# Kernel optimization log

Measured on AMD Instinct MI355X. Metric: run time of the kernel, lower is better.

The kernel has to match this reference:

```python
import math
import jax, jax.numpy as jnp
from jax import lax
import numpy as np

D_MODEL = 1024
BATCH = 8
SEQ = 8192
DEPTH = 2

CTX_LEN = 256
GRID_W = 64
EPS = 1e-6
ROPE_BASE = 10000.0
Q_BLOCK = 128
f32 = jnp.float32

H_A = 4
DH_A = 64
DV_A = 2 * DH_A
A_W = H_A * DV_A
H_B = 4
DH_B = 128
B_W = H_B * DH_B
GDN_CHUNK = 64
CONV_K = 5
H_C = 8
DH_C = 128
WIN_R = 8
WIN_C = 16
MIX_ODD = H_C * DH_C

MIX_EVEN = A_W + B_W
EVEN_IN = 3 * A_W + 4 * B_W + 4 * H_B
EVEN_CUTS = [A_W, 2 * A_W, 3 * A_W, 3 * A_W + 3 * B_W, 3 * A_W + 4 * B_W]
FF_HIDDEN = ((8 * D_MODEL // 3 + 255) // 256) * 256
N_EVEN = (DEPTH + 1) // 2
N_ODD = DEPTH // 2


def rms_norm(x, gain):
    xf = x.astype(f32)
    y = xf * lax.rsqrt(jnp.mean(xf * xf, axis=-1, keepdims=True) + EPS)
    return (y * gain.astype(f32)).astype(x.dtype)


def l2_norm(x):
    return x * lax.rsqrt(jnp.sum(x * x, axis=-1, keepdims=True) + EPS)


def heads(t, n):
    b, l, _ = t.shape
    return t.reshape(b, l, n, -1).transpose(0, 2, 1, 3)


def merge_heads(t):
    b, h, l, d = t.shape
    return t.transpose(0, 2, 1, 3).reshape(b, l, h * d)


def axial_rope(l, dim):
    n_freq = dim // 4
    inv = ROPE_BASE ** (-jnp.arange(n_freq, dtype=f32) / n_freq)
    t = jnp.arange(l)
    row = (t // GRID_W).astype(f32)
    col = (t % GRID_W).astype(f32)
    ang = jnp.concatenate([row[:, None] * inv, col[:, None] * inv], axis=-1)
    return jnp.cos(ang), jnp.sin(ang)


def apply_rope(x, cos, sin):
    xf = x.astype(f32).reshape(*x.shape[:-1], x.shape[-1] // 2, 2)
    x0, x1 = xf[..., 0], xf[..., 1]
    out = jnp.stack([x0 * cos - x1 * sin, x0 * sin + x1 * cos], axis=-1)
    return out.reshape(x.shape).astype(x.dtype)


def softmax_attention(q, k, v):
    s = jnp.einsum('bhqd,bhkd->bhqk', q, k).astype(f32) * (q.shape[-1] ** -0.5)
    return jnp.einsum('bhqk,bhkd->bhqd', jax.nn.softmax(s, axis=-1).astype(v.dtype), v)


def over_query_blocks(fn, qs):
    b, h, l, _ = qs[0].shape
    nb = l // Q_BLOCK
    blocked = tuple(jnp.moveaxis(t.reshape(b, h, nb, Q_BLOCK, t.shape[-1]), 2, 0) for t in qs)
    out = lax.map(lambda qq: fn(*qq), blocked)
    return jnp.moveaxis(out, 0, 2).reshape(b, h, l, out.shape[-1])


def diff_core(q1, q2, k1, k2, v, lam):
    scale = DH_A ** -0.5
    p1 = jax.nn.softmax(jnp.einsum('bhqd,bhkd->bhqk', q1, k1).astype(f32) * scale, axis=-1)
    p2 = jax.nn.softmax(jnp.einsum('bhqd,bhkd->bhqk', q2, k2).astype(f32) * scale, axis=-1)
    return jnp.einsum('bhqk,bhkd->bhqd', (p1 - lam * p2).astype(v.dtype), v)


def diff_attention(q, k, v, qc, kc, vc, qk_gain, lam_vec, subln, lam_init, cos, sin, ctx_out):
    lv = lam_vec.astype(f32)
    lam = jnp.exp(jnp.sum(lv[0] * lv[1])) - jnp.exp(jnp.sum(lv[2] * lv[3])) + lam_init

    def split_maps(t, gain, rope):
        t = heads(t, H_A)
        b, h, l, _ = t.shape
        t = rms_norm(t.reshape(b, h, l, 2, DH_A), gain)
        t1, t2 = t[..., 0, :], t[..., 1, :]
        if rope:
            t1, t2 = apply_rope(t1, cos, sin), apply_rope(t2, cos, sin)
        return t1, t2

    q1, q2 = split_maps(q, qk_gain[0], True)
    k1, k2 = split_maps(k, qk_gain[1], True)
    k1c, k2c = split_maps(kc, qk_gain[1], False)
    vh, vch = heads(v, H_A), heads(vc, H_A)
    k1a = jnp.concatenate([k1c, k1], axis=2)
    k2a = jnp.concatenate([k2c, k2], axis=2)
    va = jnp.concatenate([vch, vh], axis=2)
    o = over_query_blocks(lambda a, b_: diff_core(a, b_, k1a, k2a, va, lam), (q1, q2))

    def post(t):
        return merge_heads(rms_norm(t, subln) * (1.0 - lam_init))

    oc = None
    if ctx_out:
        q1c, q2c = split_maps(qc, qk_gain[0], False)
        oc = post(diff_core(q1c, q2c, k1c, k2c, vch, lam))
    return post(o), oc


def short_conv(t, w):
    c = t.shape[-1]
    y = lax.conv_general_dilated(t, w[:, None, :].astype(t.dtype), window_strides=(1,),
                                 padding=[(CONV_K // 2, CONV_K // 2)],
                                 dimension_numbers=('NWC', 'WIO', 'NWC'), feature_group_count=c)
    return jax.nn.silu(y)


def gdn_inputs(qkv, gates, conv_w, a_log, dt_bias):
    y = short_conv(qkv, conv_w).astype(f32)
    q, k, v = jnp.split(y, 3, axis=-1)
    q = l2_norm(heads(q, H_B)) * (DH_B ** -0.5)
    k = l2_norm(heads(k, H_B))
    v = heads(v, H_B)
    b, l, _ = gates.shape
    g = gates.astype(f32).transpose(0, 2, 1)
    beta = jax.nn.sigmoid(g[:, :2 * H_B]).reshape(b, 2, H_B, l)
    a = g[:, 2 * H_B:].reshape(b, 2, H_B, l)
    log_alpha = -jnp.exp(a_log.astype(f32))[None, :, :, None] * jax.nn.softplus(a + dt_bias.astype(f32)[None, :, :, None])
    return q, k, v, log_alpha, beta


def gated_delta_chunked(q, k, v, log_a, beta, s0):
    b, h, l, dk = q.shape
    dv = v.shape[-1]
    n = l // GDN_CHUNK
    rs = lambda t: t.reshape(b, h, n, GDN_CHUNK, *t.shape[3:])
    q, k, v, log_a, beta = rs(q), rs(k), rs(v), rs(log_a), rs(beta)
    g = jnp.cumsum(log_a, axis=-1)
    idx = jnp.arange(GDN_CHUNK)
    causal = idx[:, None] >= idx[None, :]
    strict = idx[:, None] > idx[None, :]
    decay = jnp.exp(jnp.where(causal, g[..., :, None] - g[..., None, :], -jnp.inf))
    kk = jnp.einsum('bhncd,bhnsd->bhncs', k, k)
    lmat = jnp.where(strict, beta[..., :, None] * decay * kk, 0.0)
    rhs = jnp.concatenate([beta[..., None] * v, (beta * jnp.exp(g))[..., None] * k], axis=-1)
    sol = lax.linalg.triangular_solve(jnp.eye(GDN_CHUNK, dtype=f32) + lmat, rhs,
                                      left_side=True, lower=True, unit_diagonal=True)
    u0, w = sol[..., :dv], sol[..., dv:]
    aqk = jnp.einsum('bhncd,bhnsd->bhncs', q, k) * decay
    qg = q * jnp.exp(g)[..., None]
    kg = k * jnp.exp(g[..., -1:] - g)[..., None]
    gl = jnp.exp(g[..., -1])

    def step(s, inp):
        u0_c, w_c, aqk_c, qg_c, kg_c, gl_c = inp
        u = u0_c - w_c @ s
        o = qg_c @ s + aqk_c @ u
        s = gl_c[..., None, None] * s + jnp.swapaxes(kg_c, -1, -2) @ u
        return s, o

    xs = tuple(jnp.moveaxis(t, 2, 0) for t in (u0, w, aqk, qg, kg, gl))
    s_fin, o = lax.scan(step, s0, xs)
    return jnp.moveaxis(o, 0, 2).reshape(b, h, l, dv), s_fin


def bidirectional_delta(lat, ctx):
    q, k, v, la, be = lat
    qc, kc, vc, lac, bec = ctx
    s0 = jnp.zeros((q.shape[0], H_B, DH_B, DH_B), f32)
    fl = lambda t: jnp.flip(t, axis=2)
    oc_f, s_f = gated_delta_chunked(qc, kc, vc, lac[:, 0], bec[:, 0], s0)
    oc_b, s_b = gated_delta_chunked(fl(qc), fl(kc), fl(vc), fl(lac[:, 1]), fl(bec[:, 1]), s0)
    o_f, _ = gated_delta_chunked(q, k, v, la[:, 0], be[:, 0], s_f)
    o_b, _ = gated_delta_chunked(fl(q), fl(k), fl(v), fl(la[:, 1]), fl(be[:, 1]), s_b)
    return o_f + fl(o_b), oc_f + fl(oc_b)


def gated_deltanet(qkv, gate, gates, qkv_c, gate_c, gates_c, conv_w, a_log, dt_bias, gain, ctx_out):
    lat = gdn_inputs(qkv, gates, conv_w, a_log, dt_bias)
    ctxi = gdn_inputs(qkv_c, gates_c, conv_w, a_log, dt_bias)
    o_lat, o_ctx = bidirectional_delta(lat, ctxi)

    def post(o, gg):
        b, l, _ = gg.shape
        o = rms_norm(o.transpose(0, 2, 1, 3), gain) * jax.nn.silu(gg.astype(f32).reshape(b, l, H_B, DH_B))
        return o.reshape(b, l, B_W).astype(gg.dtype)

    return post(o_lat, gate), (post(o_ctx, gate_c) if ctx_out else None)


def even_mixer(h, hc, w_in, w_out, qk_gain, lam_vec, subln, lam_init, conv_w, a_log, dt_bias,
               gdn_gain, cos, sin, ctx_out):
    qa, ka, va, qkv_b, g_b, gates_b = jnp.split(h @ w_in, EVEN_CUTS, axis=-1)
    qac, kac, vac, qkv_bc, g_bc, gates_bc = jnp.split(hc @ w_in, EVEN_CUTS, axis=-1)
    a_lat, a_ctx = diff_attention(qa, ka, va, qac, kac, vac, qk_gain, lam_vec, subln, lam_init,
                                  cos, sin, ctx_out)
    b_lat, b_ctx = gated_deltanet(qkv_b, g_b, gates_b, qkv_bc, g_bc, gates_bc, conv_w, a_log,
                                  dt_bias, gdn_gain, ctx_out)
    out = jnp.concatenate([a_lat, b_lat], axis=-1) @ w_out
    out_c = jnp.concatenate([a_ctx, b_ctx], axis=-1) @ w_out if ctx_out else None
    return out, out_c


def neighbourhood_attention(q, k, v, k_ctx, v_ctx, rpb):
    b, h, l, d = q.shape
    rows = l // GRID_W
    wr = min(WIN_R, rows)
    scale = d ** -0.5
    grid = lambda t: t.reshape(b, h, rows, GRID_W, d)
    qg, kg, vg = grid(q), grid(k), grid(v)
    cols = np.arange(GRID_W)
    c_start = np.clip(cols - WIN_C // 2, 0, GRID_W - WIN_C)
    col_mask = (cols[None, :] >= c_start[:, None]) & (cols[None, :] < c_start[:, None] + WIN_C)
    dc_idx = np.clip(cols[None, :] - cols[:, None] + WIN_C - 1, 0, 2 * WIN_C - 2)
    rpb_c = rpb[:, :, dc_idx]

    def row_block(r):
        r_start = jnp.clip(r - wr // 2, 0, rows - wr)
        q_r = lax.dynamic_index_in_dim(qg, r, axis=2, keepdims=False)
        k_b = lax.dynamic_slice_in_dim(kg, r_start, wr, axis=2)
        v_b = lax.dynamic_slice_in_dim(vg, r_start, wr, axis=2)
        dr_idx = r_start + jnp.arange(wr) - r + WIN_R - 1
        bias = jnp.take(rpb_c, dr_idx, axis=1).transpose(0, 2, 1, 3)
        s_lat = jnp.einsum('bhqd,bhrkd->bhqrk', q_r, k_b).astype(f32) * scale + bias.astype(f32)
        s_lat = jnp.where(col_mask[:, None, :], s_lat, -jnp.inf).reshape(b, h, GRID_W, wr * GRID_W)
        s_ctx = jnp.einsum('bhqd,bhkd->bhqk', q_r, k_ctx).astype(f32) * scale
        p = jax.nn.softmax(jnp.concatenate([s_lat, s_ctx], axis=-1), axis=-1).astype(v.dtype)
        p_lat = p[..., :wr * GRID_W].reshape(b, h, GRID_W, wr, GRID_W)
        return (jnp.einsum('bhqrk,bhrkd->bhqd', p_lat, v_b)
                + jnp.einsum('bhqk,bhkd->bhqd', p[..., wr * GRID_W:], v_ctx))

    out = lax.map(row_block, jnp.arange(rows))
    return jnp.moveaxis(out, 0, 2).reshape(b, h, l, d)


def odd_mixer(h, hc, w_in, w_out, qk_gain, rpb, ctx_out):
    q, k, v = jnp.split(h @ w_in, 3, axis=-1)
    kc, vc = jnp.split(hc @ w_in[:, MIX_ODD:], 2, axis=-1)
    q, k, v = rms_norm(heads(q, H_C), qk_gain[0]), rms_norm(heads(k, H_C), qk_gain[1]), heads(v, H_C)
    kc, vc = rms_norm(heads(kc, H_C), qk_gain[1]), heads(vc, H_C)
    out = merge_heads(neighbourhood_attention(q, k, v, kc, vc, rpb)) @ w_out
    out_c = None
    if ctx_out:
# ... rest of the reference not shown
```

## Files before the change

kernel.hip:

```cpp
#include <hip/hip_runtime.h>
#include <hip/hip_cooperative_groups.h>
#include <cstdio>
#include <cstdint>
namespace cg = cooperative_groups;

#define LAS __attribute__((address_space(3)))
typedef unsigned short bf16_t;
typedef short bf16x8 __attribute__((ext_vector_type(8)));
typedef short s16x4 __attribute__((ext_vector_type(4)));
typedef float f32x4 __attribute__((ext_vector_type(4)));
typedef float f32x16 __attribute__((ext_vector_type(16)));
typedef unsigned u32x4 __attribute__((ext_vector_type(4)));
typedef unsigned u32x2 __attribute__((ext_vector_type(2)));

#ifndef N_LAUNCH_MODE
#define N_LAUNCH_MODE 1
#endif

constexpr int DM = 1024, NLAT = 65536, NCTX = 2048, MTOT = NLAT + NCTX, SEQ = 8192, CTXL = 256, FF = 2816;
constexpr int EV_N = 3600, EV_NP = 3840, OD_N = 3072;
constexpr int NCHUNKP = 64 * 132;
constexpr int NTHREADS = 512;
constexpr int LDS_BYTES = 135168 + 16;

constexpr size_t al256(size_t x) { return (x + 255) / 256 * 256; }
constexpr size_t WS_W_EVIN = 0;
constexpr size_t WS_W_EVOUT = WS_W_EVIN + al256((size_t)EV_NP * DM * 2);
constexpr size_t WS_W_ODIN = WS_W_EVOUT + al256((size_t)DM * DM * 2);
constexpr size_t WS_W_ODOUT = WS_W_ODIN + al256((size_t)OD_N * DM * 2);
constexpr size_t WS_W_FFIN = WS_W_ODOUT + al256((size_t)DM * DM * 2);
constexpr size_t WS_W_FFOUT = WS_W_FFIN + al256((size_t)2 * 2 * FF * DM * 2);
constexpr size_t WS_MOD = WS_W_FFOUT + al256((size_t)2 * DM * FF * 2);
constexpr size_t WS_H = WS_MOD + al256((size_t)2 * 9 * 6144 * 4);
constexpr size_t WS_PROJ = WS_H + al256((size_t)MTOT * DM * 2);
constexpr size_t WS_MIX = WS_PROJ + al256((size_t)MTOT * EV_NP * 2);
constexpr size_t WS_T = WS_MIX + al256((size_t)MTOT * DM * 2);
constexpr size_t WS_AQK = WS_T + al256((size_t)NCHUNKP * 4096 * 2);
constexpr size_t WS_GV = WS_AQK + al256((size_t)NCHUNKP * 4096 * 2);
constexpr size_t WS_BV = WS_GV + al256((size_t)NCHUNKP * 64 * 4);
constexpr size_t WS_EL = WS_BV + al256((size_t)NCHUNKP * 64 * 4);
constexpr size_t WS_GATES = WS_EL + al256((size_t)NCHUNKP * 64 * 4);
constexpr size_t WS_CTXRES = WS_GATES + al256((size_t)MTOT * 16 * 4);
constexpr size_t WS_BAR = WS_CTXRES + al256((size_t)NCTX * DM * 4);
constexpr size_t WS_END = WS_BAR + 16384;

struct Params {
    const float *x, *c, *ctx, *c_ctx, *ada_w, *ada_b, *norm_mix, *norm_ffn, *ffn_w_in, *ffn_w_out, *even_w_in, *even_w_out,
        *diff_qk_gain, *diff_lambda, *diff_subln, *gdn_conv, *gdn_a_log, *gdn_dt_bias, *gdn_norm, *odd_w_in, *odd_w_out, *na_qk_gain, *na_rpb;
    float* out; unsigned char* ws; int ph_lo, ph_hi;
};

__device__ __forceinline__ float bf2f(bf16_t b) { return __uint_as_float(((unsigned)b) << 16); }
__device__ __forceinline__ bf16_t f2bf(float f) { unsigned u = __float_as_uint(f); u += 0x7FFFu + ((u >> 16) & 1u); return (bf16_t)(u >> 16); }
__device__ __forceinline__ unsigned cvtpk(float lo, float hi) { unsigned r; asm volatile("v_cvt_pk_bf16_f32 %0, %1, %2" : "=v"(r) : "v"(lo), "v"(hi)); return r; }
__device__ __forceinline__ float siluf(float v) { return v / (1.f + __expf(-v)); }
__device__ __forceinline__ void unpack8(bf16x8 v, float* f) {
#pragma unroll
    for (int i = 0; i < 8; ++i) f[i] = bf2f((bf16_t)v[i]);
}
__device__ __forceinline__ bf16x8 pack8(const float* f) {
    u32x4 w = {cvtpk(f[0], f[1]), cvtpk(f[2], f[3]), cvtpk(f[4], f[5]), cvtpk(f[6], f[7])};
    return *reinterpret_cast<bf16x8*>(&w);
}

namespace pg8 {
constexpr int BM = 256, BK = 64, HALF = 128, HTB = HALF * BK * 2, STAGE_BYTES = 8 * HTB, NXCD = 8, WGM = 8;
__host__ __device__ __forceinline__ int lds_byte(int r, int c) { const int st = (r >> 4) * 2 + (c >> 5), rr = r & 15, cc = c & 31, ob = rr * 64 + cc * 2; return st * 1024 + (ob ^ (((ob >> 9) & 1) << 5)); }
__host__ __device__ __forceinline__ void stage_rc(int b, int& R, int& C) { const int st = b / 1024, sb = b % 1024, swz = sb ^ (((sb >> 9) & 1) << 5); R = (st >> 1) * 16 + swz / 64; C = (st & 1) * 32 + (swz % 64) / 2; }
__host__ __device__ __forceinline__ int perm32(int rho) { const int n = rho >> 4, i = rho & 15; return 8 * (i >> 2) + 4 * n + (i & 3); }
struct Unit { int pm, pn; };
struct Gemm { const bf16_t* A; const bf16_t* Bt; int M, N, K; };
struct StaticOrder {
    int nM, nN, nwg, G, c;
    __device__ void init(int M, int N, int G_, int c_) { nM = M / BM; nN = N / BM; nwg = nM * nN; G = G_; c = c_; }
    __device__ bool next(int i, Unit& u) const {
        const long L = (long)i * G + c; if (L >= nwg) return false;
        int wgid = (int)L; { const int q = nwg / NXCD, r = nwg % NXCD, xcd = wgid % NXCD, off = wgid / NXCD; wgid = (xcd < r ? xcd * (q + 1) : r * (q + 1) + (xcd - r) * q) + off; }
// ... 239 lines not shown
            *(unsigned*)(dst + (size_t)(n0 + nn) * K + k0 + k2) = cvtpk(tl[k2 * 65 + nn], tl[(k2 + 1) * 65 + nn]); }
        __syncthreads();
    }
}

__device__ __forceinline__ void norm_phase(const Params& p, const float* xlat, const float* xctx, int l, int which, int nrows) {
    const int lane = threadIdx.x & 63, wid = threadIdx.x >> 6;
    bf16_t* h = (bf16_t*)(p.ws + WS_H);
    const float* mod = (const float*)(p.ws + WS_MOD) + (size_t)l * 9 * 6144;
    const float* gain = (which ? p.norm_ffn : p.norm_mix) + l * 1024;
    const int shoff = which ? 3072 : 0, scoff = which ? 4096 : 1024;
    for (int row = blockIdx.x * 8 + wid; row < nrows; row += gridDim.x * 8) {
        const bool lat = row < NLAT;
        const float* src = lat ? xlat + (size_t)row * DM : xctx + (size_t)(row - NLAT) * DM;
        const float* mr = mod + (size_t)(lat ? (row >> 13) : 8) * 6144;
        f32x4 v[4]; float ss = 0.f;
#pragma unroll
        for (int i = 0; i < 4; ++i) { v[i] = *(const f32x4*)(src + lane * 4 + 256 * i); ss += v[i][0] * v[i][0] + v[i][1] * v[i][1] + v[i][2] * v[i][2] + v[i][3] * v[i][3]; }
#pragma unroll
        for (int o = 1; o < 64; o <<= 1) ss += __shfl_xor(ss, o);
        const float rstd = rsqrtf(ss * (1.f / 1024.f) + 1e-6f);
#pragma unroll
        for (int i = 0; i < 4; ++i) { const int c0 = lane * 4 + 256 * i;
            const f32x4 g = *(const f32x4*)(gain + c0), s1 = *(const f32x4*)(mr + scoff + c0), sh = *(const f32x4*)(mr + shoff + c0);
            float y[4];
#pragma unroll
            for (int j = 0; j < 4; ++j) y[j] = v[i][j] * rstd * g[j] * (1.f + s1[j]) + sh[j];
            u32x2 w; w.x = cvtpk(y[0], y[1]); w.y = cvtpk(y[2], y[3]);
            *(u32x2*)(h + (size_t)row * DM + c0) = w; }
    }
}

__device__ __forceinline__ void prep0_phase(const Params& p) {
    const int lane = threadIdx.x & 63, wid = threadIdx.x >> 6;
    bf16_t* proj = (bf16_t*)(p.ws + WS_PROJ);
    bf16_t* qkvp = (bf16_t*)p.out;
    float* gbuf = (float*)(p.ws + WS_GATES);
    const int dsub = (lane & 7) * 8;
    const bool isrow = (lane & 7) < 4;
    float inv[4];
#pragma unroll
    for (int i = 0; i < 4; ++i) { const int pp = (lane & 7) * 4 + i; inv[i] = powf(10000.f, -(float)(pp & 15) / 16.f); }
    for (int row = blockIdx.x * 8 + wid; row < MTOT; row += gridDim.x * 8) {
        const bool lat = row < NLAT; const int t = lat ? (row & 8191) : ((row - NLAT) & 255); const int len = lat ? SEQ : CTXL;
        bf16_t* P = proj + (size_t)row * EV_NP;
        float cs[4], sn[4];
        if (lat) {
#pragma unroll
            for (int i = 0; i < 4; ++i) { const float ang = (isrow ? (float)(t >> 6) : (float)(t & 63)) * inv[i]; cs[i] = cosf(ang); sn[i] = sinf(ang); }
        } else {
#pragma unroll
            for (int i = 0; i < 4; ++i) { cs[i] = 1.f; sn[i] = 0.f; }
        }
#pragma unroll
        for (int which = 0; which < 2; ++which) {
            float v[8]; unpack8(*(const bf16x8*)(P + which * 512 + lane * 8), v);
            float ss = 0.f;
#pragma unroll
            for (int i = 0; i < 8; ++i) ss += v[i] * v[i];
            ss += __shfl_xor(ss, 1); ss += __shfl_xor(ss, 2); ss += __shfl_xor(ss, 4);
            const float rstd = rsqrtf(ss * (1.f / 64.f) + 1e-6f);
#pragma unroll
            for (int i = 0; i < 8; ++i) v[i] = v[i] * rstd * p.diff_qk_gain[which * 64 + dsub + i];
#pragma unroll
            for (int i = 0; i < 4; ++i) { const float x0 = v[2 * i], x1 = v[2 * i + 1]; v[2 * i] = x0 * cs[i] - x1 * sn[i]; v[2 * i + 1] = x0 * sn[i] + x1 * cs[i]; }
            if (which == 0) {
#pragma unroll
                for (int i = 0; i < 8; ++i) v[i] *= 0.125f * 1.4426950408889634f;
            }
            *(bf16x8*)(P + which * 512 + lane * 8) = pack8(v);
        }
#pragma unroll
        for (int i = 0; i < 3; ++i) {
            const int c0 = i * 512 + lane * 8;
            float y[8];
#pragma unroll
            for (int e = 0; e < 8; ++e) y[e] = 0.f;
#pragma unroll
            for (int j = 0; j < 5; ++j) { const int tt = t + j - 2;
                if (tt >= 0 && tt < len) { float xv[8]; unpack8(*(const bf16x8*)(proj + (size_t)(row + j - 2) * EV_NP + 1536 + c0), xv);
                    const f32x4 w0 = *(const f32x4*)(p.gdn_conv + j * 1536 + c0), w1 = *(const f32x4*)(p.gdn_conv + j * 1536 + c0 + 4);
#pragma unroll
                    for (int e = 0; e < 4; ++e) { y[e] += w0[e] * xv[e]; y[4 + e] += w1[e] * xv[4 + e]; } } }
#pragma unroll
            for (int e = 0; e < 8; ++e) y[e] = y[e] / (1.f + expf(-y[e]));
            if (i < 2) { float ss = 0.f;
#pragma unroll
                for (int e = 0; e < 8; ++e) ss += y[e] * y[e];
                ss += __shfl_xor(ss, 1); ss += __shfl_xor(ss, 2); ss += __shfl_xor(ss, 4); ss += __shfl_xor(ss, 8);
                const float s = rsqrtf(ss + 1e-6f) * (i == 0 ? 0.08838834764831845f : 1.f);
#pragma unroll
                for (int e = 0; e < 8; ++e) y[e] *= s; }
            *(bf16x8*)(qkvp + (size_t)row * 1536 + c0) = pack8(y);
        }
        if (lane < 16) { const float gv = bf2f(P[3584 + lane]); float o;
            if (lane < 8) o = 1.f / (1.f + expf(-gv));
            else { const float z = gv + p.gdn_dt_bias[lane - 8]; const float sp = z > 20.f ? z : log1pf(expf(z)); o = -expf(p.gdn_a_log[lane - 8]) * sp; }
            gbuf[(size_t)row * 16 + lane] = o; }
    }
}

__device__ __forceinline__ int gdn_row(int b, int pc, int tau, int dir) {
    const int tt = dir ? 63 - tau : tau;
    return pc < 4 ? NLAT + b * CTXL + pc * 64 + tt : b * SEQ + (pc - 4) * 64 + tt;
}
__device__ __forceinline__ void gdn_pre_phase(const Params& p, unsigned char* lds) {
    const int lane = threadIdx.x & 63, wid = threadIdx.x >> 6;
    float* Lw = (float*)(lds + wid * 16896);
    float* gs = Lw + 4096; float* bs = gs + 64;
    const bf16_t* qkvp = (const bf16_t*)p.out;
    const float* gbuf = (const float*)(p.ws + WS_GATES);
    bf16_t* Tb = (bf16_t*)(p.ws + WS_T); bf16_t* Ab = (bf16_t*)(p.ws + WS_AQK);
    float* gv = (float*)(p.ws + WS_GV); float* bv = (float*)(p.ws + WS_BV);
    const int lane0 = lane;
    for (int cp = blockIdx.x * 8 + wid; cp < NCHUNKP; cp += gridDim.x * 8) {
        int lane = lane0; asm volatile("" : "+v"(lane));
        const int r32 = lane & 31, hi = lane >> 5;
        const int pc = cp % 132, ch = cp / 132, dir = ch & 1, h = (ch >> 1) & 3, b = ch >> 3;
        { const int R = gdn_row(b, pc, lane, dir);
          float g = gbuf[(size_t)R * 16 + 8 + dir * 4 + h]; const float be = gbuf[(size_t)R * 16 + dir * 4 + h];
#pragma unroll
          for (int o = 1; o < 64; o <<= 1) { const float t = __shfl_up(g, o); if (lane >= o) g += t; }
          gs[lane] = g; bs[lane] = be; const float gl_ = __shfl(g, 63); gv[(size_t)cp * 64 + lane] = expf(g); bv[(size_t)cp * 64 + lane] = be; ((float*)(p.ws + WS_EL))[(size_t)cp * 64 + lane] = expf(gl_ - g); }
        bf16x8 kf[2][8];
#pragma unroll
        for (int mi = 0; mi < 2; ++mi) { const size_t R = (size_t)gdn_row(b, pc, 32 * mi + r32, dir);
#pragma unroll
            for (int d0 = 0; d0 < 8; ++d0) kf[mi][d0] = *(const bf16x8*)(qkvp + R * 1536 + 512 + h * 128 + d0 * 16 + hi * 8); }
        bf16_t* Ao = Ab + (size_t)cp * 4096;
#pragma unroll
        for (int mi = 0; mi < 2; ++mi) {
// ... 10 lines not shown
                const int sg = 32 * ni + r32; const float gsg = gs[sg];
#pragma unroll
                for (int r = 0; r < 16; ++r) { const int tau = 32 * mi + crow(r, hi);
                    const float dec = tau >= sg ? expf(gs[tau] - gsg) : 0.f;
                    Lw[tau * 64 + sg] = tau > sg ? bs[tau] * dec * ckk[r] : 0.f;
                    Ao[tau * 64 + sg] = f2bf(cqk[r] * dec); }
                asm volatile("" ::: "memory");
            }
        }
#pragma unroll
        for (int r = 0; r < 16; ++r) Ao[crow(r, hi) * 64 + 32 + r32] = 0;
        float Tc[64];
#pragma unroll
        for (int i = 0; i < 64; ++i) { float a = (i == lane) ? 1.f : 0.f;
#pragma unroll
            for (int j = 0; j < i; ++j) a -= Lw[i * 64 + j] * Tc[j];
            Tc[i] = a; asm volatile("" ::: "memory"); }
        bf16_t* To = Tb + (size_t)cp * 4096;
#pragma unroll
        for (int i = 0; i < 64; ++i) To[i * 64 + lane] = f2bf(Tc[i]);
    }
}

constexpr int G_KV = 0, G_QA = 16384, G_TT = 32768, G_AQ = G_TT + 9216, G_RT = G_AQ + 9216, G_UT = G_RT + 4608, G_UP = G_UT + 4608,
              G_ST = G_UP + 4608, G_VS = G_ST + 8704, G_GS = G_VS + 4096, G_BS = G_GS + 256, G_EL = G_BS + 256, G_END = G_EL + 256;
__device__ __forceinline__ void gdn_scan_phase(const Params& p, unsigned char* lds) {
    const int tid = threadIdx.x, lane0 = tid & 63, wid = tid >> 6;
    const bf16_t* qkvp = (const bf16_t*)p.out;
    const bf16_t* Tb = (const bf16_t*)(p.ws + WS_T); const bf16_t* Ab = (const bf16_t*)(p.ws + WS_AQK);
    const float* gv = (const float*)(p.ws + WS_GV); const float* bv = (const float*)(p.ws + WS_BV);
    bf16_t* obuf = (bf16_t*)(p.ws + WS_H);
    const float* gsl = (const float*)(lds + G_GS); const float* bsl = (const float*)(lds + G_BS); const float* esl = (const float*)(lds + G_EL);
    const int sr = tid >> 4, sc = (tid & 15) * 8;
    for (int wi = blockIdx.x; wi < 256; wi += gridDim.x) {
        const int chain = wi >> 2, cs = wi & 3, b = chain >> 3, h = (chain >> 1) & 3, dir = chain & 1;
        f32x16 Sacc = {};
        for (int i = tid; i < 8704 / 4; i += NTHREADS) ((unsigned*)(lds + G_ST))[i] = 0u;
        bf16x8 sk0, sk1, sq0, sq1, sT, sA, sV; float sg = 0.f;
#define GLOAD(step) do { const int pc_ = dir == 0 ? (step) : ((step) < 4 ? 3 - (step) : 4 + 127 - ((step) - 4)); \
        const size_t cp_ = (size_t)chain * 132 + pc_; \
        const size_t R0_ = (size_t)gdn_row(b, pc_, sr, dir), R1_ = (size_t)gdn_row(b, pc_, 32 + sr, dir); \
        sk0 = *(const bf16x8*)(qkvp + R0_ * 1536 + 512 + h * 128 + sc); sk1 = *(const bf16x8*)(qkvp + R1_ * 1536 + 512 + h * 128 + sc); \
        sq0 = *(const bf16x8*)(qkvp + R0_ * 1536 + h * 128 + sc); sq1 = *(const bf16x8*)(qkvp + R1_ * 1536 + h * 128 + sc); \
        sT = *(const bf16x8*)(Tb + cp_ * 4096 + tid * 8); sA = *(const bf16x8*)(Ab + cp_ * 4096 + tid * 8); \
        if (tid < 256) { const size_t Rv_ = (size_t)gdn_row(b, pc_, tid >> 2, dir); sV = *(const bf16x8*)(qkvp + Rv_ * 1536 + 1024 + h * 128 + cs * 32 + (tid & 3) * 8); } \
        if (tid < 64) sg = gv[cp_ * 64 + tid]; else if (tid < 128) sg = bv[cp_ * 64 + tid - 64]; else if (tid < 192) sg = ((const float*)(p.ws + WS_EL))[cp_ * 64 + tid - 128]; } while (0)
#define GWRITE() do { *(bf16x8*)(lds + G_KV + v_st(sr, sc)) = sk0; *(bf16x8*)(lds + G_KV + v_st(32 + sr, sc)) = sk1; \
        *(bf16x8*)(lds + G_QA + KSWZ(sr, sc * 2)) = sq0; *(bf16x8*)(lds + G_QA + KSWZ(32 + sr, sc * 2)) = sq1; \
        *(bf16x8*)(lds + G_TT + (tid >> 3) * 144 + (tid & 7) * 16) = sT; *(bf16x8*)(lds + G_AQ + (tid >> 3) * 144 + (tid & 7) * 16) = sA; \
        if (tid < 256) *(bf16x8*)(lds + G_VS + (tid >> 2) * 64 + (tid & 3) * 16) = sV; \
        if (tid < 192) ((float*)(lds + G_GS))[tid] = sg; } while (0)
        GLOAD(0);
        for (int step = 0; step < 132; ++step) {
            GWRITE();
            __syncthreads();
            if (step + 1 < 132) GLOAD(step + 1);
            int lane = lane0; asm volatile("" : "+v"(lane));
            const int r32 = lane & 31, hi = lane >> 5;
            const int vb0 = (int)(uintptr_t)(lds + G_KV) + v_rd_base(lane);
            const int pc = dir == 0 ? step : (step < 4 ? 3 - step : 4 + 127 - (step - 4));
            f32x16 acc = {};
            const int mi = wid & 1;
            if (wid < 4) {
                f32x16 acc2 = {};
                if (wid < 2) {
#pragma unroll
                    for (int d0 = 0; d0 < 8; d0 += 2) {
// ... 86 lines not shown
        unpack8(*(const bf16x8*)(obuf + ((size_t)MTOT + row) * 512 + lane * 8), bb);
        unpack8(*(const bf16x8*)(proj + (size_t)row * EV_NP + 3072 + lane * 8), g);
        float ss = 0.f;
#pragma unroll
        for (int i = 0; i < 8; ++i) { a[i] += bb[i]; ss += a[i] * a[i]; }
        ss += __shfl_xor(ss, 1); ss += __shfl_xor(ss, 2); ss += __shfl_xor(ss, 4); ss += __shfl_xor(ss, 8);
        const float rstd = rsqrtf(ss * (1.f / 128.f) + 1e-6f);
#pragma unroll
        for (int i = 0; i < 8; ++i) y[i] = a[i] * rstd * p.gdn_norm[d + i] * (g[i] / (1.f + expf(-g[i])));
        *(bf16x8*)(mix + (size_t)row * DM + 512 + lane * 8) = pack8(y);
    }
}

__device__ __forceinline__ void diffattn_phase(const Params& p, unsigned char* lds) {
    const int tid = threadIdx.x, wid = tid >> 6, lane = tid & 63, r32 = lane & 31, hi = lane >> 5;
    const bf16_t* proj = (const bf16_t*)(p.ws + WS_PROJ);
    bf16_t* mix = (bf16_t*)(p.ws + WS_MIX);
    float s01 = 0.f, s23 = 0.f;
    for (int i = 0; i < 64; ++i) { s01 += p.diff_lambda[i] * p.diff_lambda[64 + i]; s23 += p.diff_lambda[128 + i] * p.diff_lambda[192 + i]; }
    const float lam = expf(s01) - expf(s23) + 0.2f;
    float* X = (float*)lds; float* li = (float*)(lds + 131072) + wid * 64;
    LAS unsigned char* ldsl = (LAS unsigned char*)lds;
    int koff[2], voff[2];
#pragma unroll
    for (int i = 0; i < 2; ++i) {
        const int g = i * 512 + tid;
        { const int row = g >> 4, cg = (g & 15) ^ (row & 7); koff[i] = row * EV_NP + cg * 8; }
        { const int o = g * 16, st = o >> 9, w = o & 511, kk = (st >> 2) * 8 + (w >> 6);
          const int k = (kk & ~0xC) | ((kk & 4) << 1) | ((kk & 8) >> 1), cc = (st & 3) * 32 + ((w & 63) >> 4) * 8; voff[i] = k * EV_NP + cc; }
    }
    const int vbase = (int)(uintptr_t)lds + v_rd_base(lane);
    const int map = wid >> 2, wq = wid & 3;
    unsigned char* Qs = lds + 98304 + wid * 4096 + lane * 16;
    for (int it = blockIdx.x; it < 2112; it += gridDim.x) {
        int b, h, NT, qrow0;
        if (it < 2048) { b = it >> 8; h = (it >> 6) & 3; const int qb = it & 63; NT = 132; qrow0 = b * SEQ + qb * 128; }
        else { const int j = it - 2048; b = j >> 3; h = (j >> 1) & 3; NT = 4; qrow0 = NLAT + b * CTXL + (j & 1) * 128; }
        { const bf16_t* qp = proj + (size_t)(qrow0 + 32 * wq + r32) * EV_NP + h * 128 + map * 64 + hi * 8;
#pragma unroll
          for (int d0 = 0; d0 < 4; ++d0) *(bf16x8*)(Qs + d0 * 1024) = *(const bf16x8*)(qp + d0 * 16); }
        f32x16 o[4] = {}; float lsum = 0.f;
#define DDMA(j, bo) do { const bf16_t* pp_ = proj + (size_t)((j) < 4 ? NLAT + b * CTXL + 64 * (j) : b * SEQ + 64 * ((j) - 4)) * EV_NP + h * 128; \
        _Pragma("unroll") for (int i_ = 0; i_ < 2; ++i_) { \
            __builtin_amdgcn_global_load_lds((const unsigned*)(pp_ + 1024 + voff[i_]), (LAS unsigned*)(ldsl + (bo) + i_ * 8192 + wid * 1024), 16, 0, 0); \
            __builtin_amdgcn_global_load_lds((const unsigned*)(pp_ + 512 + koff[i_]), (LAS unsigned*)(ldsl + (bo) + 16384 + i_ * 8192 + wid * 1024), 16, 0, 0); } } while (0)
#define DQK(P0, P1, bo) do { P0 = (f32x16){}; P1 = (f32x16){}; const unsigned char* Ks_ = lds + (bo) + 16384; \
        _Pragma("unroll") for (int d0 = 0; d0 < 4; ++d0) { const int cb_ = (map * 64 + d0 * 16 + hi * 8) * 2; \
            const bf16x8 b0_ = *(const bf16x8*)(Ks_ + KSWZ(r32, cb_)), b1_ = *(const bf16x8*)(Ks_ + KSWZ(32 + r32, cb_)); \
            const bf16x8 qd_ = *(const bf16x8*)(Qs + d0 * 1024); \
            P0 = __builtin_amdgcn_mfma_f32_32x32x16_bf16(b0_, qd_, P0, 0, 0, 0); \
            P1 = __builtin_amdgcn_mfma_f32_32x32x16_bf16(b1_, qd_, P1, 0, 0, 0); } } while (0)
#define DSM(P0, P1) do { _Pragma("unroll") for (int r = 0; r < 16; ++r) { P0[r] = __builtin_amdgcn_exp2f(P0[r]); P1[r] = __builtin_amdgcn_exp2f(P1[r]); lsum += P0[r] + P1[r]; } \
        PK4(P0, 0, pa0); PK4(P0, 8, pa1); PK4(P1, 0, pa2); PK4(P1, 8, pa3); } while (0)
#define DSTEP(N0, N1, O0, O1, j) do { if ((j) + 1 < NT) DDMA((j) + 1, bnext); \
        DQK(N0, N1, bcur); DSM(O0, O1); pv_d0(o, vbase + bprev, pa0, pa1, pa2, pa3); \
        asm volatile("s_waitcnt vmcnt(0)" ::: "memory"); __syncthreads(); \
        { const int t_ = bprev; bprev = bcur; bcur = bnext; bnext = t_; } } while (0)
        f32x16 pA0, pA1, pB0, pB1; bf16x8 pa0, pa1, pa2, pa3;
        DDMA(0, 0); DDMA(1, 32768); asm volatile("s_waitcnt vmcnt(0)" ::: "memory"); __syncthreads();
        DQK(pA0, pA1, 0);
        int bprev = 0, bcur = 32768, bnext = 65536;
        for (int j = 1; j + 1 < NT; j += 2) { DSTEP(pB0, pB1, pA0, pA1, j); DSTEP(pA0, pA1, pB0, pB1, j + 1); }
        DSTEP(pB0, pB1, pA0, pA1, NT - 1);
        DSM(pB0, pB1); pv_d0(o, vbase + bprev, pa0, pa1, pa2, pa3);
        __syncthreads();
#undef DDMA
#undef DQK
// ... 13 lines not shown
        }
        __syncthreads();
        if (map == 0) {
#pragma unroll
            for (int d0 = 0; d0 < 4; ++d0)
#pragma unroll
                for (int r = 0; r < 16; ++r) o[d0][r] = o[d0][r] * rli[r] - X[(wq * 64 + d0 * 16 + r) * 64 + lane];
#pragma unroll
            for (int r = 0; r < 16; ++r) {
                float ss = o[0][r] * o[0][r] + o[1][r] * o[1][r] + o[2][r] * o[2][r] + o[3][r] * o[3][r];
                ss += __shfl_xor(ss, 1); ss += __shfl_xor(ss, 2); ss += __shfl_xor(ss, 4); ss += __shfl_xor(ss, 8); ss += __shfl_xor(ss, 16);
                const float rstd = rsqrtf(ss * (1.f / 128.f) + 1e-6f) * 0.8f;
                bf16_t* mp = mix + (size_t)(qrow0 + 32 * wq + crow(r, hi)) * DM + h * 128 + r32;
#pragma unroll
                for (int d0 = 0; d0 < 4; ++d0) mp[32 * d0] = f2bf(o[d0][r] * rstd * p.diff_subln[32 * d0 + r32]);
            }
        }
        __syncthreads();
    }
}

__device__ __forceinline__ void natten_phase(const Params& p, unsigned char* lds) {
    const int tid = threadIdx.x, wid = tid >> 6, lane = tid & 63, r32 = lane & 31, hi = lane >> 5;
    const bf16_t* proj = (const bf16_t*)(p.ws + WS_PROJ);
    bf16_t* mix = (bf16_t*)(p.ws + WS_MIX);
    constexpr float L2E = 1.4426950408889634f;
    unsigned char* Vl = lds; unsigned char* Kl = lds + 32768;
    float* rpbs = (float*)(lds + 65536);
    float* li = (float*)(lds + 133120) + wid * 64;
    unsigned char* Qs = lds + 67584 + wid * 8192 + lane * 16;
    const int sr = tid >> 4, sc = (tid & 15) * 8, vst0 = v_st(sr, sc), vst1 = v_st(32 + sr, sc);
    const int vb0 = (int)(uintptr_t)Vl + v_rd_base(lane);
    const float* gkp = p.na_qk_gain + 128 + sc;
    for (int it = blockIdx.x; it < 2048; it += gridDim.x) {
        const int b = it >> 8, h = (it >> 5) & 7, rq = it & 31;
        const int grow = 4 * rq + (wid >> 1), qc = (wid & 1) * 32 + r32;
        const size_t qR = (size_t)b * SEQ + grow * 64 + qc;
        for (int i = tid; i < 465; i += NTHREADS) rpbs[i] = p.na_rpb[h * 465 + i] * L2E;
        { float ss = 0.f;
#pragma unroll
          for (int d0 = 0; d0 < 8; ++d0) { float qv[8]; unpack8(*(const bf16x8*)(proj + qR * OD_N + h * 128 + d0 * 16 + hi * 8), qv);
#pragma unroll
              for (int i = 0; i < 8; ++i) ss += qv[i] * qv[i]; }
          ss = halfswap_add(ss);
          const float rs = rsqrtf(ss * (1.f / 128.f) + 1e-6f) * 0.08838834764831845f * L2E;
#pragma unroll
          for (int d0 = 0; d0 < 8; ++d0) { float qv[8]; unpack8(*(const bf16x8*)(proj + qR * OD_N + h * 128 + d0 * 16 + hi * 8), qv);
#pragma unroll
              for (int i = 0; i < 8; ++i) qv[i] *= rs * p.na_qk_gain[d0 * 16 + hi * 8 + i];
              *(bf16x8*)(Qs + d0 * 1024) = pack8(qv); } }
        int lo = 4 * rq - 4; lo = lo < 0 ? 0 : (lo > 120 ? 120 : lo);
        int hi_r = 4 * rq + 3 - 4; hi_r = hi_r < 0 ? 0 : (hi_r > 120 ? 120 : hi_r); hi_r += 7;
        const int nlat = hi_r - lo + 1, NT = nlat + 4;
        int wsr = grow - 4; wsr = wsr < 0 ? 0 : (wsr > 120 ? 120 : wsr);
        int cst = qc - 8; cst = cst < 0 ? 0 : (cst > 48 ? 48 : cst);
        f32x16 o[4] = {}; float lsum = 0.f;
        bf16x8 vs0, vs1, ks0, ks1;
#define NLOAD(j) do { const size_t R0_ = (size_t)((j) < nlat ? b * SEQ + (lo + (j)) * 64 : NLAT + b * CTXL + 64 * ((j) - nlat)) + sr; \
        const bf16_t* pp_ = proj + R0_ * OD_N + h * 128 + sc; \
        vs0 = *(const bf16x8*)(pp_ + 2048); vs1 = *(const bf16x8*)(pp_ + 2048 + (size_t)32 * OD_N); \
        ks0 = *(const bf16x8*)(pp_ + 1024); ks1 = *(const bf16x8*)(pp_ + 1024 + (size_t)32 * OD_N); } while (0)
#define KNORM(kx) do { float f_[8]; unpack8(kx, f_); float ss_ = 0.f; _Pragma("unroll") for (int i_ = 0; i_ < 8; ++i_) ss_ += f_[i_] * f_[i_]; \
        ss_ += __shfl_xor(ss_, 1); ss_ += __shfl_xor(ss_, 2); ss_ += __shfl_xor(ss_, 4); ss_ += __shfl_xor(ss_, 8); \
        const float rs_ = rsqrtf(ss_ * (1.f / 128.f) + 1e-6f); _Pragma("unroll") for (int i_ = 0; i_ < 8; ++i_) f_[i_] *= rs_ * gkp[i_]; kx = pack8(f_); } while (0)
#define NWRITE(bf) do { KNORM(ks0); KNORM(ks1); *(bf16x8*)(Vl + (bf) * 16384 + vst0) = vs0; *(bf16x8*)(Vl + (bf) * 16384 + vst1) = vs1; \
        *(bf16x8*)(Kl + (bf) * 16384 + KSWZ(sr, sc * 2)) = ks0; *(bf16x8*)(Kl + (bf) * 16384 + KSWZ(32 + sr, sc * 2)) = ks1; } while (0)
        NLOAD(0); NWRITE(0); __syncthreads();
// ... 104 lines not shown
            asm volatile("s_waitcnt vmcnt(0)" ::: "memory");
        }
    }
    __syncthreads();
}

#ifndef PROBE_REP
#define PROBE_REP 0
#endif
#define REP(k) for (int rep_ = 0; rep_ < (((PROBE_REP >> (k)) & 1) ? 2 : 1); ++rep_)
constexpr int NPH = 18;
__global__ void __launch_bounds__(NTHREADS, 2) fwd_megakernel(Params p) {
    extern __shared__ __attribute__((aligned(16))) unsigned char lds[];
    cg::grid_group grid = cg::this_grid();
    LAS unsigned char* ldsl = (LAS unsigned char*)lds;
    const int lo = p.ph_lo, hi = p.ph_hi;
#ifdef ONLY_PH
#define IN(k) (((ONLY_PH >> (k)) & 1) && lo <= (k) && (k) < hi)
#else
#define IN(k) (lo <= (k) && (k) < hi)
#endif
#define SEAM(k) do { if (IN(k) && IN((k) + 1)) { if ((k) == 0) grid.sync(); else { XcdBarrier xb_; xb_.bar = (unsigned*)(p.ws + WS_BAR); xb_.x = xb_xcc_id(); xb_.st = (volatile LAS unsigned*)(ldsl + 135168); xcd_barrier(xb_); } } } while (0)
    unsigned char* ws = p.ws;
    const bf16_t* H = (const bf16_t*)(ws + WS_H);
    bf16_t* PROJ = (bf16_t*)(ws + WS_PROJ);
    const bf16_t* MIX = (const bf16_t*)(ws + WS_MIX);
    float* CTXRES = (float*)(ws + WS_CTXRES);
    const float* MOD = (const float*)(ws + WS_MOD);
    const int G = gridDim.x, c = blockIdx.x;
    if (threadIdx.x < 4) ((volatile LAS unsigned*)(ldsl + 135168))[threadIdx.x] = 0u;
    __syncthreads();
    (void)xcd_barrier_post((unsigned*)(ws + WS_BAR), (volatile LAS unsigned*)(ldsl + 135168));

    if (IN(0)) REP(0) { ada_phase(p, lds); wconv_phase(p, lds); }
    SEAM(0);
    if (IN(1)) REP(1) norm_phase(p, p.x, p.ctx, 0, 0, MTOT);
    SEAM(1);
    if (IN(2)) REP(2) { pg8::Gemm g{H, (const bf16_t*)(ws + WS_W_EVIN), MTOT, EV_NP, DM}; pg8::StaticOrder S; S.init(MTOT, EV_NP, G, c);
        pg8::EpiBf16 E{PROJ, EV_NP}; pg8::gemm_phase(ldsl, g, S, E); }
    SEAM(2);
    if (IN(3)) prep0_phase(p);
    SEAM(3);
    if (IN(4)) REP(4) gdn_pre_phase(p, lds);
    SEAM(4);
    if (IN(5)) {
#ifndef SKIP_SCAN
        REP(20) { gdn_scan_phase(p, lds); __syncthreads(); }
#endif
#ifndef SKIP_DA
        REP(5) { diffattn_phase(p, lds); __syncthreads(); }
#endif
    }
    SEAM(5);
    if (IN(6)) REP(6) gdn_post_phase(p);
    SEAM(6);
    if (IN(7)) REP(7) { pg8::Gemm g{MIX, (const bf16_t*)(ws + WS_W_EVOUT), MTOT, DM, DM}; pg8::StaticOrder S; S.init(MTOT, DM, G, c);
        pg8::EpiResid E{p.x, p.ctx, p.out, CTXRES, MOD, 2048}; pg8::gemm_phase(ldsl, g, S, E); }
    SEAM(7);
    if (IN(8)) norm_phase(p, p.out, CTXRES, 0, 1, MTOT);
    SEAM(8);
    if (IN(9)) REP(9) { pg8::Gemm g{H, (const bf16_t*)(ws + WS_W_FFIN), MTOT, 2 * FF, DM}; pg8::StaticOrder S; S.init(MTOT, 2 * FF, G, c);
        pg8::EpiSwiglu E{PROJ, FF}; pg8::gemm_phase(ldsl, g, S, E); }
    SEAM(9);
    if (IN(10)) { pg8::Gemm g{PROJ, (const bf16_t*)(ws + WS_W_FFOUT), MTOT, DM, FF}; pg8::StaticOrder S; S.init(MTOT, DM, G, c);
        pg8::EpiResid E{p.out, CTXRES, p.out, CTXRES, MOD, 5120}; pg8::gemm_phase(ldsl, g, S, E); }
    SEAM(10);
    if (IN(11)) norm_phase(p, p.out, CTXRES, 1, 0, MTOT);
// ... 48 lines not shown
```

Baseline: 7.889 ms.

## Tabulate RoPE, slide conv window in prep0, remap blocks across XCDs

Precomputes the axial RoPE cos/sin table once in phase 0 into workspace, so prep0 no longer calls powf/cosf/sinf per row. Prep0 now handles blocks of 8 consecutive rows per wave and runs the depthwise 5-tap conv as a sliding window, so each input row is loaded once instead of five times, with the conv weights hoisted into registers. The scan, differential-attention and neighbourhood-attention phases also remap block indices so that consecutive work items fall on the same XCD, aiming at better L2 locality. In exchange it adds a small workspace table and more register pressure in prep0.

```diff
diff --git a/kernel.hip b/kernel.hip
--- a/kernel.hip
+++ b/kernel.hip
@@ -42,7 +42,8 @@
 constexpr size_t WS_GATES = WS_EL + al256((size_t)NCHUNKP * 64 * 4);
 constexpr size_t WS_CTXRES = WS_GATES + al256((size_t)MTOT * 16 * 4);
 constexpr size_t WS_BAR = WS_CTXRES + al256((size_t)NCTX * DM * 4);
-constexpr size_t WS_END = WS_BAR + 16384;
+constexpr size_t WS_ROPE = WS_BAR + 16384;
+constexpr size_t WS_END = WS_ROPE + (size_t)2 * SEQ * 32 * 4;
 
 struct Params {
     const float *x, *c, *ctx, *c_ctx, *ada_w, *ada_b, *norm_mix, *norm_ffn, *ffn_w_in, *ffn_w_out, *even_w_in, *even_w_out,
@@ -348,71 +349,77 @@
 }
 
 __device__ __forceinline__ void prep0_phase(const Params& p) {
-    const int lane = threadIdx.x & 63, wid = threadIdx.x >> 6;
+    const int lane0 = threadIdx.x & 63, wid = threadIdx.x >> 6;
     bf16_t* proj = (bf16_t*)(p.ws + WS_PROJ);
     bf16_t* qkvp = (bf16_t*)p.out;
     float* gbuf = (float*)(p.ws + WS_GATES);
-    const int dsub = (lane & 7) * 8;
-    const bool isrow = (lane & 7) < 4;
-    float inv[4];
-#pragma unroll
-    for (int i = 0; i < 4; ++i) { const int pp = (lane & 7) * 4 + i; inv[i] = powf(10000.f, -(float)(pp & 15) / 16.f); }
-    for (int row = blockIdx.x * 8 + wid; row < MTOT; row += gridDim.x * 8) {
-        const bool lat = row < NLAT; const int t = lat ? (row & 8191) : ((row - NLAT) & 255); const int len = lat ? SEQ : CTXL;
-        bf16_t* P = proj + (size_t)row * EV_NP;
-        float cs[4], sn[4];
-        if (lat) {
-#pragma unroll
-            for (int i = 0; i < 4; ++i) { const float ang = (isrow ? (float)(t >> 6) : (float)(t & 63)) * inv[i]; cs[i] = cosf(ang); sn[i] = sinf(ang); }
-        } else {
-#pragma unroll
-            for (int i = 0; i < 4; ++i) { cs[i] = 1.f; sn[i] = 0.f; }
+    const float* ropec = (const float*)(p.ws + WS_ROPE); const float* ropes = ropec + SEQ * 32;
+    constexpr int RB = 8;
+    for (int blk = blockIdx.x * 8 + wid; blk < MTOT / RB; blk += gridDim.x * 8) {
+        int lane = lane0; asm volatile("" : "+v"(lane));
+        const int row0 = blk * RB; const bool lat = row0 < NLAT; const int t0 = lat ? (row0 & 8191) : ((row0 - NLAT) & 255); const int len = lat ? SEQ : CTXL;
+        const int dsub = (lane & 7) * 8;
+        {
+            float gq[8], gk[8];
+#pragma unroll
+            for (int i = 0; i < 8; ++i) { gq[i] = p.diff_qk_gain[dsub + i] * (0.125f * 1.4426950408889634f); gk[i] = p.diff_qk_gain[64 + dsub + i]; }
+            for (int i = 0; i < RB; ++i) {
+                bf16_t* P = proj + (size_t)(row0 + i) * EV_NP;
+                f32x4 c4 = {1.f, 1.f, 1.f, 1.f}, s4 = {0.f, 0.f, 0.f, 0.f};
+                if (lat) { c4 = *(const f32x4*)(ropec + (t0 + i) * 32 + (lane & 7) * 4); s4 = *(const f32x4*)(ropes + (t0 + i) * 32 + (lane & 7) * 4); }
+#pragma unroll
+                for (int which = 0; which < 2; ++which) {
+                    float v[8]; unpack8(*(const bf16x8*)(P + which * 512 + lane * 8), v);
+                    float ss = 0.f;
+#pragma unroll
+                    for (int e = 0; e < 8; ++e) ss += v[e] * v[e];
+                    ss += __shfl_xor(ss, 1); ss += __shfl_xor(ss, 2); ss += __shfl_xor(ss, 4);
+                    const float rstd = rsqrtf(ss * (1.f / 64.f) + 1e-6f);
+#pragma unroll
+                    for (int e = 0; e < 8; ++e) v[e] = v[e] * rstd * (which ? gk[e] : gq[e]);
+#pragma unroll
+                    for (int e = 0; e < 4; ++e) { const float x0 = v[2 * e], x1 = v[2 * e + 1]; v[2 * e] = x0 * c4[e] - x1 * s4[e]; v[2 * e + 1] = x0 * s4[e] + x1 * c4[e]; }
+                    *(bf16x8*)(P + which * 512 + lane * 8) = pack8(v);
+                }
+            }
         }
-#pragma unroll
-        for (int which = 0; which < 2; ++which) {
-            float v[8]; unpack8(*(const bf16x8*)(P + which * 512 + lane * 8), v);
-            float ss = 0.f;
-#pragma unroll
-            for (int i = 0; i < 8; ++i) ss += v[i] * v[i];
-            ss += __shfl_xor(ss, 1); ss += __shfl_xor(ss, 2); ss += __shfl_xor(ss, 4);
-            const float rstd = rsqrtf(ss * (1.f / 64.f) + 1e-6f);
-#pragma unroll
-            for (int i = 0; i < 8; ++i) v[i] = v[i] * rstd * p.diff_qk_gain[which * 64 + dsub + i];
-#pragma unroll
-            for (int i = 0; i < 4; ++i) { const float x0 = v[2 * i], x1 = v[2 * i + 1]; v[2 * i] = x0 * cs[i] - x1 * sn[i]; v[2 * i + 1] = x0 * sn[i] + x1 * cs[i]; }
-            if (which == 0) {
-#pragma unroll
-                for (int i = 0; i < 8; ++i) v[i] *= 0.125f * 1.4426950408889634f;
+#pragma unroll 1
+        for (int g = 0; g < 3; ++g) {
+            const int c0 = g * 512 + lane * 8;
+            float w[5][8];
+#pragma unroll
+            for (int j = 0; j < 5; ++j) { const f32x4 w0 = *(const f32x4*)(p.gdn_conv + j * 1536 + c0), w1 = *(const f32x4*)(p.gdn_conv + j * 1536 + c0 + 4);
+#pragma unroll
+                for (int e = 0; e < 4; ++e) { w[j][e] = w0[e]; w[j][4 + e] = w1[e]; } }
+            float xm2[8], xm1[8], x0[8], xp1[8], xp2[8];
+            const bf16_t* src = proj + (size_t)row0 * EV_NP + 1536 + c0;
+#define LDROW(dst, dt) do { if (t0 + (dt) >= 0 && t0 + (dt) < len) unpack8(*(const bf16x8*)(src + (ptrdiff_t)(dt) * EV_NP), dst); else { _Pragma("unroll") for (int e_ = 0; e_ < 8; ++e_) dst[e_] = 0.f; } } while (0)
+            LDROW(xm2, -2); LDROW(xm1, -1); LDROW(x0, 0); LDROW(xp1, 1);
+            const float nsc = g == 0 ? 0.08838834764831845f : 1.f;
+            for (int i = 0; i < RB; ++i) {
+                LDROW(xp2, i + 2);
+                float y[8];
+#pragma unroll
+                for (int e = 0; e < 8; ++e) { y[e] = w[0][e] * xm2[e] + w[1][e] * xm1[e] + w[2][e] * x0[e] + w[3][e] * xp1[e] + w[4][e] * xp2[e]; y[e] = y[e] / (1.f + __expf(-y[e])); }
+                if (g < 2) { float ss = 0.f;
+#pragma unroll
+                    for (int e = 0; e < 8; ++e) ss += y[e] * y[e];
+                    ss += __shfl_xor(ss, 1); ss += __shfl_xor(ss, 2); ss += __shfl_xor(ss, 4); ss += __shfl_xor(ss, 8);
+                    const float sc_ = rsqrtf(ss + 1e-6f) * nsc;
+#pragma unroll
+                    for (int e = 0; e < 8; ++e) y[e] *= sc_; }
+                *(bf16x8*)(qkvp + (size_t)(row0 + i) * 1536 + c0) = pack8(y);
+#pragma unroll
+                for (int e = 0; e < 8; ++e) { xm2[e] = xm1[e]; xm1[e] = x0[e]; x0[e] = xp1[e]; xp1[e] = xp2[e]; }
             }
-            *(bf16x8*)(P + which * 512 + lane * 8) = pack8(v);
+#undef LDROW
         }
 #pragma unroll
-        for (int i = 0; i < 3; ++i) {
-            const int c0 = i * 512 + lane * 8;
-            float y[8];
-#pragma unroll
-            for (int e = 0; e < 8; ++e) y[e] = 0.f;
-#pragma unroll
-            for (int j = 0; j < 5; ++j) { const int tt = t + j - 2;
-                if (tt >= 0 && tt < len) { float xv[8]; unpack8(*(const bf16x8*)(proj + (size_t)(row + j - 2) * EV_NP + 1536 + c0), xv);
-                    const f32x4 w0 = *(const f32x4*)(p.gdn_conv + j * 1536 + c0), w1 = *(const f32x4*)(p.gdn_conv + j * 1536 + c0 + 4);
-#pragma unroll
-                    for (int e = 0; e < 4; ++e) { y[e] += w0[e] * xv[e]; y[4 + e] += w1[e] * xv[4 + e]; } } }
-#pragma unroll
-            for (int e = 0; e < 8; ++e) y[e] = y[e] / (1.f + expf(-y[e]));
-            if (i < 2) { float ss = 0.f;
-#pragma unroll
-                for (int e = 0; e < 8; ++e) ss += y[e] * y[e];
-                ss += __shfl_xor(ss, 1); ss += __shfl_xor(ss, 2); ss += __shfl_xor(ss, 4); ss += __shfl_xor(ss, 8);
-                const float s = rsqrtf(ss + 1e-6f) * (i == 0 ? 0.08838834764831845f : 1.f);
-#pragma unroll
-                for (int e = 0; e < 8; ++e) y[e] *= s; }
-            *(bf16x8*)(qkvp + (size_t)row * 1536 + c0) = pack8(y);
-        }
-        if (lane < 16) { const float gv = bf2f(P[3584 + lane]); float o;
-            if (lane < 8) o = 1.f / (1.f + expf(-gv));
-            else { const float z = gv + p.gdn_dt_bias[lane - 8]; const float sp = z > 20.f ? z : log1pf(expf(z)); o = -expf(p.gdn_a_log[lane - 8]) * sp; }
-            gbuf[(size_t)row * 16 + lane] = o; }
+        for (int k = 0; k < RB / 4; ++k) { const int idx = lane + 64 * k, i = idx >> 4, gi = idx & 15;
+            const float gvv = bf2f(proj[(size_t)(row0 + i) * EV_NP + 3584 + gi]); float o;
+            if (gi < 8) o = 1.f / (1.f + expf(-gvv));
+            else { const float z = gvv + p.gdn_dt_bias[gi - 8]; const float sp = z > 20.f ? z : log1pf(expf(z)); o = -expf(p.gdn_a_log[gi - 8]) * sp; }
+            gbuf[(size_t)(row0 + i) * 16 + gi] = o; }
     }
 }
 
@@ -489,7 +496,8 @@
     bf16_t* obuf = (bf16_t*)(p.ws + WS_H);
     const float* gsl = (const float*)(lds + G_GS); const float* bsl = (const float*)(lds + G_BS); const float* esl = (const float*)(lds + G_EL);
     const int sr = tid >> 4, sc = (tid & 15) * 8;
-    for (int wi = blockIdx.x; wi < 256; wi += gridDim.x) {
+    const int vblk = (gridDim.x % 8 == 0) ? (int)((blockIdx.x & 7) * (gridDim.x >> 3) + (blockIdx.x >> 3)) : (int)blockIdx.x;
+    for (int wi = vblk; wi < 256; wi += gridDim.x) {
         const int chain = wi >> 2, cs = wi & 3, b = chain >> 3, h = (chain >> 1) & 3, dir = chain & 1;
         f32x16 Sacc = {};
         for (int i = tid; i < 8704 / 4; i += NTHREADS) ((unsigned*)(lds + G_ST))[i] = 0u;
@@ -642,7 +650,8 @@
     const int vbase = (int)(uintptr_t)lds + v_rd_base(lane);
     const int map = wid >> 2, wq = wid & 3;
     unsigned char* Qs = lds + 98304 + wid * 4096 + lane * 16;
-    for (int it = blockIdx.x; it < 2112; it += gridDim.x) {
+    const int vblk = (gridDim.x % 8 == 0) ? (int)((blockIdx.x & 7) * (gridDim.x >> 3) + (blockIdx.x >> 3)) : (int)blockIdx.x;
+    for (int it = vblk; it < 2112; it += gridDim.x) {
         int b, h, NT, qrow0;
         if (it < 2048) { b = it >> 8; h = (it >> 6) & 3; const int qb = it & 63; NT = 132; qrow0 = b * SEQ + qb * 128; }
         else { const int j = it - 2048; b = j >> 3; h = (j >> 1) & 3; NT = 4; qrow0 = NLAT + b * CTXL + (j & 1) * 128; }
@@ -722,7 +731,8 @@
     const int sr = tid >> 4, sc = (tid & 15) * 8, vst0 = v_st(sr, sc), vst1 = v_st(32 + sr, sc);
     const int vb0 = (int)(uintptr_t)Vl + v_rd_base(lane);
     const float* gkp = p.na_qk_gain + 128 + sc;
-    for (int it = blockIdx.x; it < 2048; it += gridDim.x) {
+    const int vblk = (gridDim.x % 8 == 0) ? (int)((blockIdx.x & 7) * (gridDim.x >> 3) + (blockIdx.x >> 3)) : (int)blockIdx.x;
+    for (int it = vblk; it < 2048; it += gridDim.x) {
         const int b = it >> 8, h = (it >> 5) & 7, rq = it & 31;
         const int grow = 4 * rq + (wid >> 1), qc = (wid & 1) * 32 + r32;
         const size_t qR = (size_t)b * SEQ + grow * 64 + qc;
@@ -893,7 +903,11 @@
     __syncthreads();
     (void)xcd_barrier_post((unsigned*)(ws + WS_BAR), (volatile LAS unsigned*)(ldsl + 135168));
 
-    if (IN(0)) REP(0) { ada_phase(p, lds); wconv_phase(p, lds); }
+    if (IN(0)) REP(0) { ada_phase(p, lds); wconv_phase(p, lds);
+        { float* rc = (float*)(ws + WS_ROPE); float* rs = rc + SEQ * 32;
+          for (int e = blockIdx.x * NTHREADS + threadIdx.x; e < SEQ * 32; e += gridDim.x * NTHREADS) { const int t = e >> 5, pp = e & 31;
+              const float inv = powf(10000.f, -(float)(pp & 15) / 16.f); const float ang = (pp < 16 ? (float)(t >> 6) : (float)(t & 63)) * inv;
+              rc[e] = cosf(ang); rs[e] = sinf(ang); } } }
     SEAM(0);
     if (IN(1)) REP(1) norm_phase(p, p.x, p.ctx, 0, 0, MTOT);
     SEAM(1);
```

After: 7.669 ms. 2.8% less time.
